# Performance work log

Hardware: AMD Instinct MI355X
Metric: run time of the kernel (lower is better)

## Reference

```python
"""One inference step (prompt group + sample group) of a hybrid conditioned decoder trunk.

Per layer (pre-RMSNorm, adaLN shift/scale/gate from conditioning c, plain residual adds):
  h = h + 1/2 * gate1 * SwiGLU_1(mod(rmsnorm(h)))
  h = h + gate_m * W_out( concat[ ConvModuleGroup, MultiScalePoolGroup ] (W_in mod(rmsnorm(h))) )
  h = h + 1/2 * gate2 * SwiGLU_2(mod(rmsnorm(h)))
final RMSNorm.

Token mixers share ONE input projection W_in (D_MODEL -> 2*D_CONV + D_POOL) and ONE output
projection W_out (D_MIX -> D_MODEL):
  A (Conformer conv module, D_CONV channels = 8 heads x 64): GLU -> causal depthwise conv (width 31)
    -> LayerNorm over the D_CONV channels -> swish; the W_out rows of this group are its second
    pointwise projection.
  B (multi-scale pooling, D_POOL channels = 4 groups x 128): trailing mean over 2/4/8/16 positions
    (cumulative-sum form, mean over available positions) minus the token, per-group linear map,
    per-channel scale.

Inputs:
  x_prompt (BATCH, SEQ, D_MODEL), x_sample (DEC_BATCH, DEC_SEQ, D_MODEL)
  state_conv (DEPTH, DEC_BATCH, CONV_WIDTH-1, D_CONV): last 30 GLU outputs (depthwise-conv inputs)
  state_pool (DEPTH, DEC_BATCH, POOL_MAX-1, D_POOL): last 15 pooling-mixer inputs
  c_prompt (BATCH, D_MODEL), c_sample (DEC_BATCH, D_MODEL), then weights (leading DEPTH axis).
Outputs (tuple):
  y_prompt (BATCH, SEQ, D_MODEL)
  y_sample (DEC_BATCH, DEC_SEQ, D_MODEL)
  new_state_conv_prompt (DEPTH, BATCH, CONV_WIDTH-1, D_CONV)
  new_state_pool_prompt (DEPTH, BATCH, POOL_MAX-1, D_POOL)
  new_state_conv_sample (DEPTH, DEC_BATCH, CONV_WIDTH-1, D_CONV)
  new_state_pool_sample (DEPTH, DEC_BATCH, POOL_MAX-1, D_POOL)
"""
import jax, jax.numpy as jnp
from jax import lax

D_MODEL = 1024
BATCH = 8
SEQ = 2048
DEPTH = 1
DEC_BATCH = 128
DEC_SEQ = 8
PAST_LEN = 16384

D_MIX = D_MODEL
D_CONV = D_MIX // 2
D_POOL = D_MIX - D_CONV
CONV_WIDTH = 31
POOL_WINDOWS = (2, 4, 8, 16)
POOL_GROUPS = len(POOL_WINDOWS)
POOL_GROUP_DIM = D_POOL // POOL_GROUPS
POOL_MAX = max(POOL_WINDOWS)
D_FF = 2816
N_MOD = 9
HALF = 0.5
EPS = 1e-6


def _rmsnorm(x, g):
    xf = x.astype(jnp.float32)
    y = xf * lax.rsqrt(jnp.mean(xf * xf, axis=-1, keepdims=True) + EPS)
    return (y * g.astype(jnp.float32)).astype(x.dtype)


def _layernorm(x, g, b):
    xf = x.astype(jnp.float32)
    mu = jnp.mean(xf, axis=-1, keepdims=True)
    var = jnp.mean(jnp.square(xf - mu), axis=-1, keepdims=True)
    y = (xf - mu) * lax.rsqrt(var + EPS)
    return (y * g.astype(jnp.float32) + b.astype(jnp.float32)).astype(x.dtype)


def _swiglu(x, w_up, w_down):
    gu = x @ w_up
    g, u = jnp.split(gu, 2, axis=-1)
    return (jax.nn.silu(g) * u) @ w_down


def _depthwise_causal_conv(u_ext, w_dw, b_dw):
    c = u_ext.shape[-1]
    out = lax.conv_general_dilated(
        u_ext, w_dw[:, None, :], window_strides=(1,), padding='VALID',
        dimension_numbers=('NWC', 'WIO', 'NWC'), feature_group_count=c)
    return out + b_dw


def _pool_mix(u_ext, pos0, w_pool, pool_scale):
    bsz, text, _ = u_ext.shape
    t = text - (POOL_MAX - 1)
    uf = u_ext.astype(jnp.float32)
    s0 = jnp.concatenate([jnp.zeros((bsz, 1, D_POOL), jnp.float32), jnp.cumsum(uf, axis=1)], axis=1)
    pos = pos0 + jnp.arange(t, dtype=jnp.int32)
    u_cur = uf[:, POOL_MAX - 1:]
    outs = []
    for gi, w in enumerate(POOL_WINDOWS):
        sl = slice(gi * POOL_GROUP_DIM, (gi + 1) * POOL_GROUP_DIM)
        win_sum = s0[:, POOL_MAX:POOL_MAX + t, sl] - s0[:, POOL_MAX - w:POOL_MAX - w + t, sl]
        count = jnp.minimum(pos + 1, w).astype(jnp.float32)[None, :, None]
        outs.append(win_sum / count - u_cur[:, :, sl])
    pooled = jnp.stack(outs, axis=2).astype(u_ext.dtype)
    mixed = jnp.einsum('btgc,gcd->btgd', pooled, w_pool)
    return mixed.reshape(bsz, t, D_POOL) * pool_scale


def _layer(x, c, conv_prev, pool_prev, pos0,
           w_ada, b_ada, g_ffn1, w_ffn1_up, w_ffn1_down, g_mix, w_in, w_dw, b_dw,
           ln_g, ln_b, w_pool, pool_scale, w_out, g_ffn2, w_ffn2_up, w_ffn2_down):
    bsz = x.shape[0]
    mod = (jax.nn.silu(c) @ w_ada + b_ada).reshape(bsz, N_MOD, 1, D_MODEL)
    sh1, sc1, gt1 = mod[:, 0], mod[:, 1], mod[:, 2]
    shm, scm, gtm = mod[:, 3], mod[:, 4], mod[:, 5]
    sh2, sc2, gt2 = mod[:, 6], mod[:, 7], mod[:, 8]

    x = x + HALF * gt1 * _swiglu(_rmsnorm(x, g_ffn1) * (1 + sc1) + sh1, w_ffn1_up, w_ffn1_down)

    hm = _rmsnorm(x, g_mix) * (1 + scm) + shm
    proj = hm @ w_in
    a = proj[..., :D_CONV]
    g = proj[..., D_CONV:2 * D_CONV]
    u_pool = proj[..., 2 * D_CONV:]
    u_conv = a * jax.nn.sigmoid(g)
    conv_ext = jnp.concatenate([conv_prev, u_conv], axis=1)
    v = _depthwise_causal_conv(conv_ext, w_dw, b_dw)
    v = jax.nn.silu(_layernorm(v, ln_g, ln_b))
    pool_ext = jnp.concatenate([pool_prev, u_pool], axis=1)
    p = _pool_mix(pool_ext, pos0, w_pool, pool_scale)
    mix = jnp.concatenate([v, p], axis=-1) @ w_out
    x = x + gtm * mix

    x = x + HALF * gt2 * _swiglu(_rmsnorm(x, g_ffn2) * (1 + sc2) + sh2, w_ffn2_up, w_ffn2_down)
    return x, conv_ext[:, -(CONV_WIDTH - 1):], pool_ext[:, -(POOL_MAX - 1):]


def setup_inputs(seed: int = 0) -> dict:
    key = jax.random.key(seed)
    ks = jax.random.split(key, 26)

    def nrm(k, shape, scale=1.0):
        return jax.random.normal(k, shape, jnp.float32) * scale

    def gain(k, shape):
        return 1.0 + nrm(k, shape, 0.05)

    return {
        "x_prompt": nrm(ks[0], (BATCH, SEQ, D_MODEL)),
        "x_sample": nrm(ks[1], (DEC_BATCH, DEC_SEQ, D_MODEL)),
        "state_conv": nrm(ks[2], (DEPTH, DEC_BATCH, CONV_WIDTH - 1, D_CONV), 0.5),
        "state_pool": nrm(ks[3], (DEPTH, DEC_BATCH, POOL_MAX - 1, D_POOL)),
        "c_prompt": nrm(ks[4], (BATCH, D_MODEL)),
        "c_sample": nrm(ks[5], (DEC_BATCH, D_MODEL)),
        "w_ada": nrm(ks[6], (DEPTH, D_MODEL, N_MOD * D_MODEL), 0.02),
        "b_ada": nrm(ks[7], (DEPTH, N_MOD * D_MODEL), 0.01),
        "g_ffn1": gain(ks[8], (DEPTH, D_MODEL)),
        "w_ffn1_up": nrm(ks[9], (DEPTH, D_MODEL, 2 * D_FF), D_MODEL ** -0.5),
        "w_ffn1_down": nrm(ks[10], (DEPTH, D_FF, D_MODEL), D_FF ** -0.5),
        "g_mix": gain(ks[11], (DEPTH, D_MODEL)),
        "w_in": nrm(ks[12], (DEPTH, D_MODEL, 2 * D_CONV + D_POOL), D_MODEL ** -0.5),
        "w_dw": nrm(ks[13], (DEPTH, CONV_WIDTH, D_CONV), CONV_WIDTH ** -0.5),
        "b_dw": nrm(ks[14], (DEPTH, D_CONV), 0.01),
        "ln_g": gain(ks[15], (DEPTH, D_CONV)),
        "ln_b": nrm(ks[16], (DEPTH, D_CONV), 0.01),
        "w_pool": nrm(ks[17], (DEPTH, POOL_GROUPS, POOL_GROUP_DIM, POOL_GROUP_DIM), POOL_GROUP_DIM ** -0.5),
        "pool_scale": gain(ks[18], (DEPTH, D_POOL)),
        "w_out": nrm(ks[19], (DEPTH, D_MIX, D_MODEL), D_MIX ** -0.5),
        "g_ffn2": gain(ks[20], (DEPTH, D_MODEL)),
        "w_ffn2_up": nrm(ks[21], (DEPTH, D_MODEL, 2 * D_FF), D_MODEL ** -0.5),
        "w_ffn2_down": nrm(ks[22], (DEPTH, D_FF, D_MODEL), D_FF ** -0.5),
        "g_final": gain(ks[23], (D_MODEL,)),
    }


def reference(x_prompt, x_sample, state_conv, state_pool, c_prompt, c_sample,
              w_ada, b_ada, g_ffn1, w_ffn1_up, w_ffn1_down, g_mix, w_in, w_dw, b_dw,
              ln_g, ln_b, w_pool, pool_scale, w_out, g_ffn2, w_ffn2_up, w_ffn2_down, g_final):
    h_p, h_s = x_prompt, x_sample
    conv_p, pool_p, conv_s, pool_s = [], [], [], []
    for l in range(DEPTH):
        params = (w_ada[l], b_ada[l], g_ffn1[l], w_ffn1_up[l], w_ffn1_down[l], g_mix[l], w_in[l],
                  w_dw[l], b_dw[l], ln_g[l], ln_b[l], w_pool[l], pool_scale[l], w_out[l],
                  g_ffn2[l], w_ffn2_up[l], w_ffn2_down[l])
        bp = h_p.shape[0]
        zero_conv = jnp.zeros((bp, CONV_WIDTH - 1, D_CONV), h_p.dtype)
        zero_pool = jnp.zeros((bp, POOL_MAX - 1, D_POOL), h_p.dtype)
        h_p, cp, pp = _layer(h_p, c_prompt, zero_conv, zero_pool, 0, *params)
        h_s, cs, ps = _layer(h_s, c_sample, state_conv[l], state_pool[l], PAST_LEN, *params)
        conv_p.append(cp)
        pool_p.append(pp)
        conv_s.append(cs)
        pool_s.append(ps)
    y_prompt = _rmsnorm(h_p, g_final)
    y_sample = _rmsnorm(h_s, g_final)
    return (y_prompt, y_sample, jnp.stack(conv_p), jnp.stack(pool_p), jnp.stack(conv_s), jnp.stack(pool_s))
```

## Files before the change

kernel.hip:

```cpp
#include <hip/hip_runtime.h>
#include <hip/hip_cooperative_groups.h>
#include <cstdio>
#include <cstdint>
namespace cg = cooperative_groups;
#define MK_MULTI_LAUNCH 0
namespace pg8 {
#define PG8_LAS __attribute__((address_space(3)))
typedef unsigned short bf16_t;
typedef short bf16x8 __attribute__((ext_vector_type(8)));
typedef float f32x4 __attribute__((ext_vector_type(4)));
typedef unsigned u32x4 __attribute__((ext_vector_type(4)));
constexpr int BM = 256, BK = 64, HALF = 128, HTB = HALF * BK * 2  , STAGE_BYTES = 8 * HTB, NXCD = 8, WGM = 8;

__host__ __device__ __forceinline__ int lds_byte(int r, int c) { const int st = (r >> 4) * 2 + (c >> 5), rr = r & 15, cc = c & 31, ob = rr * 64 + cc * 2; return st * 1024 + (ob ^ (((ob >> 9) & 1) << 5)); }
__host__ __device__ __forceinline__ void stage_rc(int b, int& R, int& C) { const int st = b / 1024, sb = b % 1024, swz = sb ^ (((sb >> 9) & 1) << 5); R = (st >> 1) * 16 + swz / 64; C = (st & 1) * 32 + (swz % 64) / 2; }
__host__ __device__ __forceinline__ int perm32(int rho) { const int n = rho >> 4, i = rho & 15; return 8 * (i >> 2) + 4 * n + (i & 3); }

struct Unit { int pm, pn; };
struct Gemm { const bf16_t* A; const bf16_t* Bt; int M, N, K; };

struct StaticOrder {
    int nM, nN, nwg, G, c;
    __host__ __device__ void init(int M, int N, int G_, int c_) { nM = M / BM; nN = N / BM; nwg = nM * nN; G = G_; c = c_; }
    __host__ __device__ bool next(int i, Unit& u) const {
// ... 104 lines not shown
    const char* cA = (const char*)g.A + (size_t)cur.pm * tstep; const char* cB = (const char*)g.Bt + (size_t)cur.pn * tstep;
    S.a_ready(cur);
    if constexpr (SP2) {
        PG8_STAGE(PG8_SB(0, 0), cB, voffB); PG8_STAGE(PG8_SB(0, 1), cB + hstep, voffB); PG8_STAGE(PG8_SA(0, 0), cA, voffA); PG8_STAGE(PG8_SA(0, 1), cA + hstep, voffA);
        if (wr == 1) PG8_BAR;
        PG8_WAIT_V(2); PG8_BAR;
        PG8_STAGE(PG8_SB(1, 0), cB + kstep, voffB); PG8_STAGE(PG8_SA(1, 0), cA + kstep, voffA); PG8_STAGE(PG8_SB(1, 1), cB + hstep + kstep, voffB);
        PG8_WAIT_V(6); PG8_BAR;
    } else {
        PG8_STAGE(PG8_SB(0, 0), cB, voffB); PG8_STAGE(PG8_SA(0, 0), cA, voffA); PG8_STAGE(PG8_SB(0, 1), cB + hstep, voffB); PG8_STAGE(PG8_SA(0, 1), cA + hstep, voffA);
        if (wr == 1) PG8_BAR;
        PG8_WAIT_V(4); PG8_BAR;
        PG8_STAGE(PG8_SB(1, 0), cB + kstep, voffB); PG8_STAGE(PG8_SA(1, 0), cA + kstep, voffA); PG8_STAGE(PG8_SB(1, 1), cB + hstep + kstep, voffB);
        PG8_WAIT_V(6); PG8_BAR;
    }
    for (;;) {
        const bool has_next = S.next(ui + 1, nxt);
        const char* nA = has_next ? (const char*)g.A + (size_t)nxt.pm * tstep : cA; const char* nB = has_next ? (const char*)g.Bt + (size_t)nxt.pn * tstep : cB;
        for (int t = 0; t < nt; t += 2) {
            const bool last = (t == nt - 2);
            const char* a1 = cA + (size_t)(t + 1) * kstep;
            const char* a2 = last ? nA : cA + (size_t)(t + 2) * kstep; const char* b2 = last ? nB : cB + (size_t)(t + 2) * kstep;
            const char* a3 = a2 + kstep; const char* b3 = b2 + kstep;
            if (last && has_next) S.a_ready(nxt);
            if constexpr (SP2) {
            PG8_LDB(B0, 0, 0); PG8_LDB(B1, 0, 1); PG8_SCHED; PG8_LDA(At, 0, 0); PG8_STAGE(PG8_SA(1, 1), a1 + hstep, voffA);
            PG8_WAIT_V(8); PG8_WAIT_L(0); PG8_BAR; PG8_MMA(0, 0, At, B0); PG8_MMA(0, 1, At, B1); PG8_BAR; PG8_SCHED;
            PG8_LDA(At, 0, 1); PG8_STAGE(PG8_SB(0, 0), b2, voffB); PG8_STAGE(PG8_SB(0, 1), b2 + hstep, voffB); PG8_STAGE(PG8_SA(0, 0), a2, voffA);
            PG8_WAIT_V(8); PG8_WAIT_L(0); PG8_BAR; PG8_MMA(1, 0, At, B0); PG8_MMA(1, 1, At, B1); PG8_BAR; PG8_SCHED;
            PG8_LDB(B0, 1, 0); PG8_LDB(B1, 1, 1); PG8_SCHED; PG8_LDA(At, 1, 0); PG8_STAGE(PG8_SA(0, 1), a2 + hstep, voffA);
            PG8_WAIT_V(8); PG8_WAIT_L(0); PG8_BAR; PG8_MMA(0, 0, At, B0); PG8_MMA(0, 1, At, B1); PG8_BAR; PG8_SCHED;
            PG8_LDA(At, 1, 1); PG8_STAGE(PG8_SB(1, 0), b3, voffB); PG8_STAGE(PG8_SB(1, 1), b3 + hstep, voffB); PG8_STAGE(PG8_SA(1, 0), a3, voffA);
            PG8_WAIT_V(8); PG8_WAIT_L(0); PG8_BAR; PG8_MMA(1, 0, At, B0); PG8_MMA(1, 1, At, B1); PG8_BAR; PG8_SCHED;
            } else {
            PG8_LDB(B0, 0, 0); PG8_SCHED; PG8_LDA(At, 0, 0); PG8_STAGE(PG8_SA(1, 1), a1 + hstep, voffA);
            PG8_WAIT_L(8); PG8_BAR; PG8_WAIT_L(0); PG8_MMA(0, 0, At, B0); PG8_BAR; PG8_SCHED;
            PG8_LDB(B1, 0, 1); PG8_STAGE(PG8_SB(0, 0), b2, voffB);
            PG8_BAR; PG8_WAIT_L(0); PG8_MMA(0, 1, At, B1); PG8_BAR;
            PG8_LDA(At, 0, 1); PG8_STAGE(PG8_SA(0, 0), a2, voffA);
            PG8_BAR; PG8_WAIT_L(0); PG8_MMA(1, 0, At, B0); PG8_BAR; PG8_SCHED;
            PG8_STAGE(PG8_SB(0, 1), b2 + hstep, voffB);
            PG8_WAIT_V(6); PG8_BAR; PG8_MMA(1, 1, At, B1); PG8_BAR;
            PG8_LDB(B0, 1, 0); PG8_SCHED; PG8_LDA(At, 1, 0); PG8_STAGE(PG8_SA(0, 1), a2 + hstep, voffA);
            PG8_WAIT_L(8); PG8_BAR; PG8_WAIT_L(0); PG8_MMA(0, 0, At, B0); PG8_BAR; PG8_SCHED;
            PG8_LDB(B1, 1, 1); PG8_STAGE(PG8_SB(1, 0), b3, voffB);
            PG8_BAR; PG8_WAIT_L(0); PG8_MMA(0, 1, At, B1); PG8_BAR;
            PG8_LDA(At, 1, 1); PG8_STAGE(PG8_SA(1, 0), a3, voffA);
            PG8_BAR; PG8_WAIT_L(0); PG8_MMA(1, 0, At, B0); PG8_BAR; PG8_SCHED;
            PG8_STAGE(PG8_SB(1, 1), b3 + hstep, voffB);
            PG8_WAIT_V(6); PG8_BAR; PG8_MMA(1, 1, At, B1); PG8_BAR;
            }
        }
        if constexpr (ALIGN_EPI) { if (wr == 0) PG8_BAR; }
        if constexpr (!Epi::AFTER_DRAIN) { E(acc, cur, wr, wc, fr, fq); S.done(cur); }
        if (!has_next) break;
#pragma unroll
        for (int a = 0; a < 2; ++a)
#pragma unroll
            for (int b = 0; b < 2; ++b)
#pragma unroll
                for (int m = 0; m < 4; ++m)
#pragma unroll
                    for (int n = 0; n < 2; ++n) acc[a][b][m][n] = (f32x4){0.f, 0.f, 0.f, 0.f};
        cur = nxt; cA = nA; cB = nB; ++ui;
        if constexpr (ALIGN_EPI) { if (wr == 1) PG8_BAR; }
    }
    PG8_WAIT_V(0);
    if constexpr (!ALIGN_EPI) { if (wr == 0) PG8_BAR; }
    PG8_BAR;
    if constexpr (Epi::AFTER_DRAIN) { E.fused(acc, cur, wr, wc, fr, fq, lds, wid, lane); S.done(cur); }
#undef PG8_SA
#undef PG8_SB
#undef PG8_STAGE
#undef PG8_LDA
#undef PG8_LDB
#undef PG8_MMA
#undef PG8_WAIT_V
#undef PG8_WAIT_L
#undef PG8_BAR
#undef PG8_SCHED
}
}

#ifndef MK_MULTI_LAUNCH
#define MK_MULTI_LAUNCH 0
#endif
#define LAS __attribute__((address_space(3)))
typedef unsigned short bf16;
typedef float f32x4 __attribute__((ext_vector_type(4)));
typedef unsigned v4u __attribute__((ext_vector_type(4)));
typedef unsigned v2u __attribute__((ext_vector_type(2)));
typedef short bf16x8 __attribute__((ext_vector_type(8)));

constexpr int D = 1024, NP = 16384  , NS = 1024  , M = NP + NS, SEQ = 2048, DSEQ = 8, NBP = 8, NBS = 128, NB = NBP + NBS;
constexpr int FF = 2816, DC = 512, DP = 512, CW = 31, PM = 16, NMOD = 9, MODN = NMOD * D;
constexpr float EPS = 1e-6f;
constexpr size_t O_Y = 0, O_NSCP = (size_t)M * D, O_NSPP = O_NSCP + (size_t)NBP * 30 * DC, O_NSCS = O_NSPP + (size_t)NBP * 15 * DP, O_NSPS = O_NSCS + (size_t)NBS * 30 * DC;
constexpr size_t MiB = 1u << 20;
constexpr size_t WS_MOD = 1 * MiB;
constexpr size_t WS_WUP1 = 6 * MiB;
constexpr size_t WS_WDN1 = 17 * MiB;
constexpr size_t WS_WIN = 23 * MiB;
constexpr size_t WS_WOUT = 26 * MiB;
constexpr size_t WS_WUP2 = 28 * MiB;
constexpr size_t WS_WDN2 = 39 * MiB;
constexpr size_t WS_WADA = 45 * MiB;
constexpr size_t WS_SC = 63 * MiB;
constexpr size_t WS_A = 64 * MiB;
constexpr size_t WS_ACT = 98 * MiB;
constexpr size_t WS_END = 192 * MiB;
constexpr int LDS_BYTES = 147456;
constexpr int BAR_LDS_OFF = 131072 + 256;

__device__ __forceinline__ unsigned f2bf(float f) { unsigned u = __builtin_bit_cast(unsigned, f); return (u + 0x7fffu + ((u >> 16) & 1u)) >> 16; }
__device__ __forceinline__ unsigned pk2(float lo, float hi) { return f2bf(lo) | (f2bf(hi) << 16); }
__device__ __forceinline__ float bf2f(bf16 b) { return __builtin_bit_cast(float, (unsigned)b << 16); }
__device__ __forceinline__ float wave_sum(float v) {
#pragma unroll
    for (int o = 1; o < 64; o <<= 1) v += __shfl_xor(v, o);
    return v;
}
#define LDS_WAIT() asm volatile("s_waitcnt lgkmcnt(0)" ::: "memory")
#define XB_TMO      128
#define XB_XCNT(j)  (256  + 64 * (j))
#define XB_XSUB(j)  (1280 + 64 * (j))
#define XB_XGEN(j)  (2304 + 64 * (j))
#define XB_TOP      3328
#define XB_TOPGEN   3392
#define XCD_BAR_WORDS 3456
#define XB_SPIN_CAP (1u << 18)

__device__ __forceinline__ unsigned xb_ld(unsigned* p)              { return __hip_atomic_load(p, __ATOMIC_RELAXED, __HIP_MEMORY_SCOPE_AGENT); }
__device__ __forceinline__ unsigned xb_add(unsigned* p, unsigned v) { return __hip_atomic_fetch_add(p, v, __ATOMIC_RELAXED, __HIP_MEMORY_SCOPE_AGENT); }
__device__ __forceinline__ unsigned xb_xcc_id() { return (unsigned)__builtin_amdgcn_s_getreg((3 << 11) | 20) & 0xFu; }
#define XB_SPIN(cond, bar) do { unsigned _sp = 0; while (cond) { __builtin_amdgcn_s_sleep(1); \
    if ((++_sp & 255u) == 0u) { if (xb_ld(&(bar)[XB_TMO])) break; if (_sp > XB_SPIN_CAP) { atomicAdd(&(bar)[XB_TMO], 1u); break; } } } } while (0)

struct XcdBarrier {
    unsigned* bar; unsigned x;
    volatile LAS unsigned* st;
};

__device__ __forceinline__ XcdBarrier xcd_barrier_post(unsigned* bar, volatile LAS unsigned* st) {
    XcdBarrier b; b.bar = bar; b.x = xb_xcc_id(); b.st = st;
    if (threadIdx.x == 0) (void)xb_add(&bar[XB_XCNT(b.x)], 1u);
    return b;
}
__device__ __forceinline__ void xcd_barrier_complete(unsigned* bar, unsigned x, unsigned& nloc, unsigned& nx) {
    const unsigned G = gridDim.x * gridDim.y * gridDim.z;
    unsigned sum, cnt, mine, sp = 0u;
    for (;;) {
        sum = 0u; cnt = 0u; mine = 0u;
#pragma unroll
        for (unsigned j = 0; j < 16; ++j) { const unsigned c = xb_ld(&bar[XB_XCNT(j)]); sum += c; cnt += (c > 0u) ? 1u : 0u; mine = (j == x) ? c : mine; }
        if (sum == G) break;
        __builtin_amdgcn_s_sleep(1);
        if ((++sp & 255u) == 0u) { if (xb_ld(&bar[XB_TMO])) break; if (sp > XB_SPIN_CAP) { atomicAdd(&bar[XB_TMO], 1u); break; } }
    }
    nloc = mine > 0u ? mine : 1u; nx = cnt > 0u ? cnt : 1u;
}

__device__ __forceinline__ void xcd_barrier(const XcdBarrier& b) {
    asm volatile("s_waitcnt vmcnt(0)" ::: "memory");
    __syncthreads();
    if (threadIdx.x == 0) {
        unsigned* bar = b.bar;
// ... 53 lines not shown
            transpose_item(a.in[l ? I_WDN2 : I_WDN1], D, (bf16*)(ws + (l ? WS_WDN2 : WS_WDN1)), FF, kb * 64, nb * 32, nb * 32, scr, lane); continue; } r -= 2 * I_DN;
        if (r < I_IN) { const int nblk = 1536 / 32, kb = r / nblk, nb = r % nblk, n0 = nb * 32;
            transpose_item(a.in[I_WIN], 1536, (bf16*)(ws + WS_WIN), D, kb * 64, n0, n0 < 1024 ? pair_row(n0, 512) : n0, scr, lane); continue; } r -= I_IN;
        { const int nblk = D / 32, kb = r / nblk, nb = r % nblk; transpose_item(a.in[I_WOUT], D, (bf16*)(ws + WS_WOUT), D, kb * 64, nb * 32, nb * 32, scr, lane); }
    }
    const int gt = blockIdx.x * 512 + tid, NGT = G * 512;
    for (int i = gt; i < 144 * D / 4; i += NGT) { const int row = i / (D / 4), c4 = i % (D / 4);
        f32x4 v = (f32x4){0.f, 0.f, 0.f, 0.f};
        if (row < NBP) v = *(const f32x4*)(a.in[I_CP] + (size_t)row * D + c4 * 4); else if (row < NB) v = *(const f32x4*)(a.in[I_CS] + (size_t)(row - NBP) * D + c4 * 4);
        v2u o; o.x = pk2(v[0] * pg8::sigmoid_f(v[0]), v[1] * pg8::sigmoid_f(v[1])); o.y = pk2(v[2] * pg8::sigmoid_f(v[2]), v[3] * pg8::sigmoid_f(v[3]));
        *(v2u*)((bf16*)(ws + WS_SC) + (size_t)row * D + c4 * 4) = o; }
    for (int it = gt; it < 1024 * 64; it += NGT) { const int n = it & 1023, gc = it >> 10, g = gc >> 4, c8 = gc & 15;
        float acc[8];
#pragma unroll
        for (int i = 0; i < 8; ++i) acc[i] = 0.f;
        const float* wo = a.in[I_WOUT] + (size_t)(512 + 128 * g) * D + n; const float* ps = a.in[I_PSCALE] + 128 * g; const float* wp = a.in[I_WPOOL] + (size_t)(g * 128 + c8 * 8) * 128;
#pragma unroll 4
        for (int d = 0; d < 128; ++d) { const float w = wo[(size_t)d * D] * ps[d];
#pragma unroll
            for (int i = 0; i < 8; ++i) acc[i] = __builtin_fmaf(wp[i * 128 + d], w, acc[i]); }
        v4u o; o.x = pk2(acc[0], acc[1]); o.y = pk2(acc[2], acc[3]); o.z = pk2(acc[4], acc[5]); o.w = pk2(acc[6], acc[7]);
        *(v4u*)((bf16*)(ws + WS_WOUT) + (size_t)n * D + 512 + 128 * g + c8 * 8) = o; }
}

__device__ __forceinline__ void p1_mod(const Args& a, int G) {
    const int tid = threadIdx.x, lane = tid & 63, wave = __builtin_amdgcn_readfirstlane(tid >> 6), fr = lane & 15, fq = lane >> 4;
    const bf16* Wt = (const bf16*)(a.ws + WS_WADA); const bf16* SC = (const bf16*)(a.ws + WS_SC); float* mod = (float*)(a.ws + WS_MOD);
    const int gw = blockIdx.x * 8 + wave, NGW = G * 8;
    for (int item = gw; item < (MODN / 16) * 3; item += NGW) {
        const int nt = item / 3, bg = item % 3, n0 = nt * 16, b0 = bg * 48;
        f32x4 acc[3];
#pragma unroll
        for (int i = 0; i < 3; ++i) acc[i] = (f32x4){0.f, 0.f, 0.f, 0.f};
        const bf16* wp = Wt + (size_t)(n0 + fr) * D + fq * 8; const bf16* sp = SC + (size_t)(b0 + fr) * D + fq * 8;
#pragma unroll 4
        for (int ks = 0; ks < D / 32; ++ks) { const bf16x8 wf = *(const bf16x8*)(wp + ks * 32);
#pragma unroll
            for (int i = 0; i < 3; ++i) { const bf16x8 sf = *(const bf16x8*)(sp + (size_t)i * 16 * D + ks * 32); acc[i] = __builtin_amdgcn_mfma_f32_16x16x32_bf16(wf, sf, acc[i], 0, 0, 0); } }
        const int n = n0 + 4 * fq, slot = n >> 10, col = n & 1023, kind = slot % 3;
        const f32x4 bias = *(const f32x4*)(a.in[I_BADA] + n);
        f32x4 gv = (f32x4){1.f, 1.f, 1.f, 1.f};
        if (kind == 1) gv = *(const f32x4*)(a.in[slot == 1 ? I_G1 : (slot == 4 ? I_GM : I_G2)] + col);
        const float gs = (slot == 2 || slot == 8) ? 0.5f : 1.0f;
#pragma unroll
        for (int i = 0; i < 3; ++i) { const int b = b0 + 16 * i + fr; f32x4 v = acc[i] + bias;
            if (kind == 1) v = gv * (v + 1.0f); else if (kind == 2) v = v * gs;
            if (b < NB) *(f32x4*)(mod + (size_t)b * MODN + n) = v; }
    }
}

template <bool FROM_X> __device__ __forceinline__ void norm_phase(const Args& a, int G, int slot_shift) {
    const int tid = threadIdx.x, lane = tid & 63, wave = __builtin_amdgcn_readfirstlane(tid >> 6);
    const float* mod = (const float*)(a.ws + WS_MOD); bf16* A = (bf16*)(a.ws + WS_A);
    const int gw = blockIdx.x * 8 + wave, NGW = G * 8;
    for (int row = gw; row < M; row += NGW) {
        const float* src = FROM_X ? (row < NP ? a.in[I_XP] + (size_t)row * D : a.in[I_XS] + (size_t)(row - NP) * D) : a.out + (size_t)row * D;
        const f32x4* xr = (const f32x4*)src + lane;
        f32x4 v[4]; float s = 0.f;
#pragma unroll
        for (int j = 0; j < 4; ++j) { v[j] = xr[64 * j]; s += (v[j].x * v[j].x + v[j].y * v[j].y) + (v[j].z * v[j].z + v[j].w * v[j].w); }
        const float r = 1.0f / sqrtf(wave_sum(s) * (1.0f / D) + EPS);
        const float* mrow = mod + (size_t)pg8::mod_row(row) * MODN + (size_t)slot_shift * D;
        const f32x4* sh = (const f32x4*)mrow + lane; const f32x4* cs = (const f32x4*)(mrow + D) + lane;
        v2u* o8 = (v2u*)(A + (size_t)row * D) + lane;
#pragma unroll
        for (int j = 0; j < 4; ++j) { const f32x4 c = cs[64 * j], h = sh[64 * j]; const f32x4 y = v[j] * r * c + h; v2u o; o.x = pk2(y.x, y.y); o.y = pk2(y.z, y.w); o8[64 * j] = o; }
    }
}
__device__ __forceinline__ void final_norm_phase(const Args& a, int G) {
    const int tid = threadIdx.x, lane = tid & 63, wave = __builtin_amdgcn_readfirstlane(tid >> 6);
    const int gw = blockIdx.x * 8 + wave, NGW = G * 8;
    const f32x4* gf = (const f32x4*)a.in[I_GF] + lane;
    for (int row = gw; row < M; row += NGW) {
        f32x4* xr = (f32x4*)(a.out + (size_t)row * D) + lane;
        f32x4 v[4]; float s = 0.f;
#pragma unroll
        for (int j = 0; j < 4; ++j) { v[j] = xr[64 * j]; s += (v[j].x * v[j].x + v[j].y * v[j].y) + (v[j].z * v[j].z + v[j].w * v[j].w); }
        const float r = 1.0f / sqrtf(wave_sum(s) * (1.0f / D) + EPS);
#pragma unroll
        for (int j = 0; j < 4; ++j) xr[64 * j] = v[j] * r * gf[64 * j];
    }
}

__device__ __forceinline__ void mixer_phase(const Args& a, LAS unsigned char* lds, int G) {
    const int tid = threadIdx.x, lane = tid & 63, wave = __builtin_amdgcn_readfirstlane(tid >> 6), c = tid;
    const bf16* U = (const bf16*)(a.ws + WS_ACT); bf16* A = (bf16*)(a.ws + WS_A);
    LAS float* vbuf = (LAS float*)lds;
    float wdw[CW];
#pragma unroll
    for (int k = 0; k < CW; ++k) wdw[k] = a.in[I_WDW][k * DC + c];
    const float bdw = a.in[I_BDW][c];
    const int gi = c >> 7, win = 2 << gi;
    for (int uidx = blockIdx.x; uidx < M / 8; uidx += G) {
        const bool prompt = uidx < NP / 8;
        const int b = prompt ? uidx / (SEQ / 8) : uidx - NP / 8, t0 = prompt ? (uidx % (SEQ / 8)) * 8 : 0, row0 = prompt ? b * SEQ + t0 : NP + b * 8;
        float in[38];
        if (prompt) {
#pragma unroll
            for (int i = 0; i < 38; ++i) in[i] = (t0 - 30 + i >= 0) ? bf2f(U[(size_t)(row0 - 30 + i) * D + c]) : 0.f;
        } else {
            const float* st = a.in[I_SCONV] + (size_t)b * 30 * DC + c;
#pragma unroll
            for (int i = 0; i < 30; ++i) in[i] = st[i * DC];
#pragma unroll
            for (int i = 30; i < 38; ++i) in[i] = bf2f(U[(size_t)(row0 + i - 30) * D + c]);
        }
#pragma unroll
        for (int tt = 0; tt < 8; ++tt) { float s = bdw;
#pragma unroll
            for (int k = 0; k < CW; ++k) s = __builtin_fmaf(wdw[k], in[tt + k], s);
            vbuf[tt * DC + c] = s; }
        if (prompt) { if (t0 + 8 > SEQ - 30) {
#pragma unroll
                for (int tt = 0; tt < 8; ++tt) if (t0 + tt >= SEQ - 30) a.out[O_NSCP + (size_t)(b * 30 + t0 + tt - (SEQ - 30)) * DC + c] = in[30 + tt]; }
        } else { float* o = a.out + O_NSCS + (size_t)b * 30 * DC + c;
#pragma unroll
            for (int e = 8; e < 38; ++e) o[(e - 8) * DC] = in[e]; }
        float pin[23];
        if (prompt) {
#pragma unroll
            for (int i = 0; i < 23; ++i) pin[i] = (t0 - 15 + i >= 0) ? bf2f(U[(size_t)(row0 - 15 + i) * D + DC + c]) : 0.f;
        } else {
            const float* st = a.in[I_SPOOL] + (size_t)b * 15 * DP + c;
#pragma unroll
            for (int i = 0; i < 15; ++i) pin[i] = st[i * DP];
#pragma unroll
            for (int i = 15; i < 23; ++i) pin[i] = bf2f(U[(size_t)(row0 + i - 15) * D + DC + c]);
        }
#pragma unroll
        for (int tt = 0; tt < 8; ++tt) { const float cur = pin[15 + tt];
            const float s2 = cur + pin[14 + tt], s4 = s2 + (pin[13 + tt] + pin[12 + tt]), s8 = s4 + ((pin[11 + tt] + pin[10 + tt]) + (pin[9 + tt] + pin[8 + tt]));
            const float s16 = s8 + (((pin[7 + tt] + pin[6 + tt]) + (pin[5 + tt] + pin[4 + tt])) + ((pin[3 + tt] + pin[2 + tt]) + (pin[1 + tt] + pin[0 + tt])));
            const float s = gi == 0 ? s2 : (gi == 1 ? s4 : (gi == 2 ? s8 : s16));
            const int cnt = prompt ? (t0 + tt + 1 < win ? t0 + tt + 1 : win) : win;
            A[(size_t)(row0 + tt) * D + DC + c] = (bf16)f2bf(s / (float)cnt - cur); }
        if (prompt) { if (t0 + 8 > SEQ - 15) {
#pragma unroll
                for (int tt = 0; tt < 8; ++tt) if (t0 + tt >= SEQ - 15) a.out[O_NSPP + (size_t)(b * 15 + t0 + tt - (SEQ - 15)) * DP + c] = pin[15 + tt]; }
        } else { float* o = a.out + O_NSPS + (size_t)b * 15 * DP + c;
#pragma unroll
            for (int e = 8; e < 23; ++e) o[(e - 8) * DP] = pin[e]; }
        LDS_WAIT(); __syncthreads();
        { const LAS float* vr = vbuf + wave * DC + lane * 8; const f32x4 x0 = *(const LAS f32x4*)vr, x1 = *(const LAS f32x4*)(vr + 4);
            const float mean = wave_sum((x0.x + x0.y) + (x0.z + x0.w) + (x1.x + x1.y) + (x1.z + x1.w)) * (1.0f / DC);
            const f32x4 d0 = x0 - mean, d1 = x1 - mean;
            const float var = wave_sum((d0.x * d0.x + d0.y * d0.y) + (d0.z * d0.z + d0.w * d0.w) + (d1.x * d1.x + d1.y * d1.y) + (d1.z * d1.z + d1.w * d1.w)) * (1.0f / DC);
            const float rstd = 1.0f / sqrtf(var + EPS);
            const f32x4 g0 = *(const f32x4*)(a.in[I_LNG] + lane * 8), g1 = *(const f32x4*)(a.in[I_LNG] + lane * 8 + 4), b0 = *(const f32x4*)(a.in[I_LNB] + lane * 8), b1 = *(const f32x4*)(a.in[I_LNB] + lane * 8 + 4);
            f32x4 y0 = d0 * rstd * g0 + b0, y1 = d1 * rstd * g1 + b1;
#pragma unroll
            for (int j = 0; j < 4; ++j) { y0[j] = y0[j] * pg8::sigmoid_f(y0[j]); y1[j] = y1[j] * pg8::sigmoid_f(y1[j]); }
            v4u o; o.x = pk2(y0.x, y0.y); o.y = pk2(y0.z, y0.w); o.z = pk2(y1.x, y1.y); o.w = pk2(y1.z, y1.w);
            *(v4u*)(A + (size_t)(row0 + wave) * D + lane * 8) = o; }
        LDS_WAIT(); __syncthreads();
    }
}

constexpr int N_PHASES = 13;
__global__ void __launch_bounds__(512, 2) fwd_megakernel(Args args) {
    extern __shared__ __attribute__((aligned(16))) unsigned char lds_raw[];
    LAS unsigned char* lds = (LAS unsigned char*)lds_raw;
    const int G = gridDim.x, lo = args.ph_lo, hi = args.ph_hi;
    unsigned char* ws = args.ws;
    float* mod = (float*)(ws + WS_MOD);
    bf16* Abuf = (bf16*)(ws + WS_A); bf16* ACT = (bf16*)(ws + WS_ACT);
#define IN(k) (lo <= (k) && (k) < hi)
    volatile LAS unsigned* bst = (volatile LAS unsigned*)(lds + BAR_LDS_OFF);
    if (threadIdx.x < 4) bst[threadIdx.x] = 0u;
    __syncthreads();
    XcdBarrier bar; bar.bar = (unsigned*)ws; bar.x = 0; bar.st = nullptr;
    if (!MK_MULTI_LAUNCH) bar = xcd_barrier_post((unsigned*)ws, bst);
    if (hi > N_PHASES) cg::this_grid().sync();
#if MK_MULTI_LAUNCH
#define SEAM(k) do { } while (0)
#else
#define SEAM(k) do { if (IN(k) && IN((k) + 1)) xcd_barrier(bar); } while (0)
#endif
    if (IN(0)) { p0_prologue(args, lds, G); } SEAM(0);
    if (IN(1)) { p1_mod(args, G); } SEAM(1);
    if (IN(2)) { norm_phase<true>(args, G, 0); } SEAM(2);
    if (IN(3)) { pg8::Gemm g{Abuf, (const bf16*)(ws + WS_WUP1), M, 2 * FF, D}; pg8::StaticOrder S; S.init(M, 2 * FF, G, (int)blockIdx.x);
        pg8::EpiGate<0> E{ACT, FF}; pg8::gemm_phase<pg8::EpiGate<0>, pg8::StaticOrder, true, true>(lds, g, S, E); } SEAM(3);
    if (IN(4)) { pg8::Gemm g{ACT, (const bf16*)(ws + WS_WDN1), M, D, FF}; pg8::StaticOrder S; S.init(M, D, G, (int)blockIdx.x);
        pg8::EpiResid<true> E{args.in[I_XP], args.in[I_XS], args.out, mod + 2 * D}; pg8::gemm_phase<pg8::EpiResid<true>, pg8::StaticOrder, true, true>(lds, g, S, E); } SEAM(4);
    if (IN(5)) { norm_phase<false>(args, G, 3); } SEAM(5);
    if (IN(6)) { pg8::Gemm g{Abuf, (const bf16*)(ws + WS_WIN), M, 1536, D}; pg8::StaticOrder S; S.init(M, 1536, G, (int)blockIdx.x);
        pg8::EpiGate<1> E{ACT, D}; pg8::gemm_phase<pg8::EpiGate<1>, pg8::StaticOrder, true, true>(lds, g, S, E); } SEAM(6);
    if (IN(7)) { mixer_phase(args, lds, G); } SEAM(7);
    if (IN(8)) { pg8::Gemm g{Abuf, (const bf16*)(ws + WS_WOUT), M, D, D}; pg8::StaticOrder S; S.init(M, D, G, (int)blockIdx.x);
        pg8::EpiResid<false> E{nullptr, nullptr, args.out, mod + 5 * D}; pg8::gemm_phase<pg8::EpiResid<false>, pg8::StaticOrder, true, true>(lds, g, S, E); } SEAM(8);
    if (IN(9)) { norm_phase<false>(args, G, 6); } SEAM(9);
    if (IN(10)) { pg8::Gemm g{Abuf, (const bf16*)(ws + WS_WUP2), M, 2 * FF, D}; pg8::StaticOrder S; S.init(M, 2 * FF, G, (int)blockIdx.x);
        pg8::EpiGate<0> E{ACT, FF}; pg8::gemm_phase<pg8::EpiGate<0>, pg8::StaticOrder, true, true>(lds, g, S, E); } SEAM(10);
    if (IN(11)) { pg8::Gemm g{ACT, (const bf16*)(ws + WS_WDN2), M, D, FF}; pg8::StaticOrder S; S.init(M, D, G, (int)blockIdx.x);
        pg8::EpiResid<false> E{nullptr, nullptr, args.out, mod + 8 * D}; pg8::gemm_phase<pg8::EpiResid<false>, pg8::StaticOrder, true, true>(lds, g, S, E); } SEAM(11);
    if (IN(12)) { final_norm_phase(args, G); }
#undef IN
#undef SEAM
}

extern "C" void kernel_launch(void* const* d_in, const int* in_sizes, int n_in, void* d_out, int out_size, void* d_ws, size_t ws_size, hipStream_t stream) {
    static int grid = 0;
    if (grid == 0) {
        if (n_in != 24 || ws_size < WS_END) { fprintf(stderr, "kernel_launch: unexpected n_in %d / ws %zu\n", n_in, ws_size); grid = -1; return; }
        int dev = 0, cus = 0, per_cu = 0;
        (void)hipGetDevice(&dev); (void)hipDeviceGetAttribute(&cus, hipDeviceAttributeMultiprocessorCount, dev);
        if (hipFuncSetAttribute((const void*)fwd_megakernel, hipFuncAttributeMaxDynamicSharedMemorySize, LDS_BYTES) != hipSuccess) { fprintf(stderr, "kernel_launch: hipFuncSetAttribute failed\n"); grid = -1; return; }
        if (hipOccupancyMaxActiveBlocksPerMultiprocessor(&per_cu, (const void*)fwd_megakernel, 512, LDS_BYTES) != hipSuccess || per_cu < 1) { fprintf(stderr, "kernel_launch: occupancy query says %d blocks/CU\n", per_cu); per_cu = 1; (void)hipGetLastError(); }
        grid = cus;
        if (grid <= 0) grid = 256;
    }
    if (grid < 0) return;
    Args a{};
    for (int i = 0; i < 24; ++i) a.in[i] = (const float*)d_in[i];
    a.out = (float*)d_out; a.ws = (unsigned char*)d_ws;
#if MK_MULTI_LAUNCH
    for (int ph = 0; ph < N_PHASES; ++ph) { a.ph_lo = ph; a.ph_hi = ph + 1; hipLaunchKernelGGL(fwd_megakernel, dim3(grid), dim3(512), LDS_BYTES, stream, a); }
#else
    a.ph_lo = 0; a.ph_hi = N_PHASES;
    if (hipMemsetAsync(d_ws, 0, 16384, stream) != hipSuccess) { fprintf(stderr, "kernel_launch: memset of the barrier words failed\n"); return; }
    void* kargs[] = {&a};
    hipError_t e = hipLaunchCooperativeKernel((const void*)fwd_megakernel, dim3(grid), dim3(512), kargs, LDS_BYTES, stream);
    if (e != hipSuccess) fprintf(stderr, "kernel_launch: cooperative launch failed: %s (grid %d)\n", hipGetErrorString(e), grid);
#endif
}
```

Before: 1.138 ms.

## Stage mixer inputs through LDS with 16-row units and register prefetch

The mixer phase now processes 16-token units. Each unit's conv and pool input rows, including the halo, are loaded into registers with vectorized 16-byte global loads, written into LDS, and the next unit is prefetched while the current one computes. The per-channel scalar global bf16 loads become LDS reads, and neighbouring units no longer reload overlapping halo rows. This costs more LDS, more registers for the prefetch buffers, and a different work decomposition. A PROBE_DUP macro to repeat phases is also added but defaults to 0.

```diff
diff --git a/kernel.hip b/kernel.hip
--- a/kernel.hip
+++ b/kernel.hip
@@ -210,6 +210,9 @@
 }
 }
 
+#ifndef PROBE_DUP
+#define PROBE_DUP 0
+#endif
 #ifndef MK_MULTI_LAUNCH
 #define MK_MULTI_LAUNCH 0
 #endif
@@ -429,79 +432,112 @@
     }
 }
 
+constexpr int MIX_CONV_ROWS = 46, MIX_POOL_ROWS = 31, MIX_POOL_OFF = MIX_CONV_ROWS * 1024, MIX_V_OFF = MIX_POOL_OFF + MIX_POOL_ROWS * 1024, MIX_NU = NS / 16 + NP / 16;
+#define MIX_DECODE(u_, prompt_, b_, t0_, row0_) const bool prompt_ = (u_) >= NS / 16; const int b_ = prompt_ ? ((u_) - NS / 16) / (SEQ / 16) : (u_) * 2, t0_ = prompt_ ? (((u_) - NS / 16) % (SEQ / 16)) * 16 : 0, row0_ = prompt_ ? b_ * SEQ + t0_ : NP + (u_) * 16
+#define MIX_LOAD(u_) do { MIX_DECODE(u_, p_, bb_, tt0_, r0_); (void)p_; (void)bb_; (void)tt0_; \
+        _Pragma("unroll") for (int k = 0; k < 6; ++k) { const int q = tid + 512 * k; if (q < MIX_CONV_ROWS * 64) pc[k] = *(const v4u*)(U + (long)(r0_ - 30 + (q >> 6)) * D + (q & 63) * 8); } \
+        _Pragma("unroll") for (int k = 0; k < 4; ++k) { const int q = tid + 512 * k; if (q < MIX_POOL_ROWS * 64) pp[k] = *(const v4u*)(U + (long)(r0_ - 15 + (q >> 6)) * D + DC + (q & 63) * 8); } } while (0)
 __device__ __forceinline__ void mixer_phase(const Args& a, LAS unsigned char* lds, int G) {
     const int tid = threadIdx.x, lane = tid & 63, wave = __builtin_amdgcn_readfirstlane(tid >> 6), c = tid;
     const bf16* U = (const bf16*)(a.ws + WS_ACT); bf16* A = (bf16*)(a.ws + WS_A);
-    LAS float* vbuf = (LAS float*)lds;
+    LAS bf16* convT = (LAS bf16*)lds; LAS bf16* poolT = (LAS bf16*)(lds + MIX_POOL_OFF); LAS float* vbuf = (LAS float*)(lds + MIX_V_OFF);
     float wdw[CW];
 #pragma unroll
     for (int k = 0; k < CW; ++k) wdw[k] = a.in[I_WDW][k * DC + c];
     const float bdw = a.in[I_BDW][c];
     const int gi = c >> 7, win = 2 << gi;
-    for (int uidx = blockIdx.x; uidx < M / 8; uidx += G) {
-        const bool prompt = uidx < NP / 8;
-        const int b = prompt ? uidx / (SEQ / 8) : uidx - NP / 8, t0 = prompt ? (uidx % (SEQ / 8)) * 8 : 0, row0 = prompt ? b * SEQ + t0 : NP + b * 8;
-        float in[38];
-        if (prompt) {
-#pragma unroll
-            for (int i = 0; i < 38; ++i) in[i] = (t0 - 30 + i >= 0) ? bf2f(U[(size_t)(row0 - 30 + i) * D + c]) : 0.f;
-        } else {
-            const float* st = a.in[I_SCONV] + (size_t)b * 30 * DC + c;
-#pragma unroll
-            for (int i = 0; i < 30; ++i) in[i] = st[i * DC];
-#pragma unroll
-            for (int i = 30; i < 38; ++i) in[i] = bf2f(U[(size_t)(row0 + i - 30) * D + c]);
+    v4u pc[6], pp[4];
+    int uidx = blockIdx.x;
+    if (uidx < MIX_NU) MIX_LOAD(uidx);
+    for (; uidx < MIX_NU; uidx += G) {
+#pragma unroll
+        for (int k = 0; k < 6; ++k) { const int q = tid + 512 * k; if (q < MIX_CONV_ROWS * 64) *(LAS v4u*)(convT + (q >> 6) * 512 + (q & 63) * 8) = pc[k]; }
+#pragma unroll
+        for (int k = 0; k < 4; ++k) { const int q = tid + 512 * k; if (q < MIX_POOL_ROWS * 64) *(LAS v4u*)(poolT + (q >> 6) * 512 + (q & 63) * 8) = pp[k]; }
+        LDS_WAIT(); __syncthreads();
+        if (uidx + G < MIX_NU) MIX_LOAD(uidx + G);
+        MIX_DECODE(uidx, prompt, b0, t0, row0);
+#pragma unroll 1
+        for (int g = 0; g < 2; ++g) {
+            const int tb = t0 + g * 8, b = prompt ? b0 : b0 + g;
+            float in[38];
+            { const LAS bf16* tp = convT + (g * 8) * 512 + c;
+                if (prompt) {
+                    if (tb >= 30) {
+#pragma unroll
+                        for (int i = 0; i < 38; ++i) in[i] = bf2f(tp[i * 512]);
+                    } else {
+#pragma unroll
+                        for (int i = 0; i < 38; ++i) { const float x = bf2f(tp[i * 512]); in[i] = (tb - 30 + i >= 0) ? x : 0.f; }
+                    }
+                } else {
+                    const float* st = a.in[I_SCONV] + (size_t)b * 30 * DC + c;
+#pragma unroll
+                    for (int i = 0; i < 30; ++i) in[i] = st[i * DC];
+#pragma unroll
+                    for (int i = 30; i < 38; ++i) in[i] = bf2f(tp[i * 512]);
+                } }
+#pragma unroll
+            for (int tt = 0; tt < 8; ++tt) { float s = bdw;
+#pragma unroll
+                for (int k = 0; k < CW; ++k) s = __builtin_fmaf(wdw[k], in[tt + k], s);
+                vbuf[(g * 8 + tt) * DC + c] = s; }
+            if (prompt) { if (tb + 8 > SEQ - 30) {
+#pragma unroll
+                    for (int tt = 0; tt < 8; ++tt) if (tb + tt >= SEQ - 30) a.out[O_NSCP + (size_t)(b * 30 + tb + tt - (SEQ - 30)) * DC + c] = in[30 + tt]; }
+            } else { float* o = a.out + O_NSCS + (size_t)b * 30 * DC + c;
+#pragma unroll
+                for (int e = 8; e < 38; ++e) o[(e - 8) * DC] = in[e]; }
+            float pin[23];
+            { const LAS bf16* tp = poolT + (g * 8) * 512 + c;
+                if (prompt) {
+                    if (tb >= 15) {
+#pragma unroll
+                        for (int i = 0; i < 23; ++i) pin[i] = bf2f(tp[i * 512]);
+                    } else {
+#pragma unroll
+                        for (int i = 0; i < 23; ++i) { const float x = bf2f(tp[i * 512]); pin[i] = (tb - 15 + i >= 0) ? x : 0.f; }
+                    }
+                } else {
+                    const float* st = a.in[I_SPOOL] + (size_t)b * 15 * DP + c;
+#pragma unroll
+                    for (int i = 0; i < 15; ++i) pin[i] = st[i * DP];
+#pragma unroll
+                    for (int i = 15; i < 23; ++i) pin[i] = bf2f(tp[i * 512]);
+                } }
+#pragma unroll
+            for (int tt = 0; tt < 8; ++tt) { const float cur = pin[15 + tt];
+                const float s2 = cur + pin[14 + tt], s4 = s2 + (pin[13 + tt] + pin[12 + tt]), s8 = s4 + ((pin[11 + tt] + pin[10 + tt]) + (pin[9 + tt] + pin[8 + tt]));
+                const float s16 = s8 + (((pin[7 + tt] + pin[6 + tt]) + (pin[5 + tt] + pin[4 + tt])) + ((pin[3 + tt] + pin[2 + tt]) + (pin[1 + tt] + pin[0 + tt])));
+                const float s = gi == 0 ? s2 : (gi == 1 ? s4 : (gi == 2 ? s8 : s16));
+                const int cnt = prompt ? (tb + tt + 1 < win ? tb + tt + 1 : win) : win;
+                A[(size_t)(row0 + g * 8 + tt) * D + DC + c] = (bf16)f2bf(s / (float)cnt - cur); }
+            if (prompt) { if (tb + 8 > SEQ - 15) {
+#pragma unroll
+                    for (int tt = 0; tt < 8; ++tt) if (tb + tt >= SEQ - 15) a.out[O_NSPP + (size_t)(b * 15 + tb + tt - (SEQ - 15)) * DP + c] = pin[15 + tt]; }
+            } else { float* o = a.out + O_NSPS + (size_t)b * 15 * DP + c;
+#pragma unroll
+                for (int e = 8; e < 23; ++e) o[(e - 8) * DP] = pin[e]; }
         }
-#pragma unroll
-        for (int tt = 0; tt < 8; ++tt) { float s = bdw;
-#pragma unroll
-            for (int k = 0; k < CW; ++k) s = __builtin_fmaf(wdw[k], in[tt + k], s);
-            vbuf[tt * DC + c] = s; }
-        if (prompt) { if (t0 + 8 > SEQ - 30) {
-#pragma unroll
-                for (int tt = 0; tt < 8; ++tt) if (t0 + tt >= SEQ - 30) a.out[O_NSCP + (size_t)(b * 30 + t0 + tt - (SEQ - 30)) * DC + c] = in[30 + tt]; }
-        } else { float* o = a.out + O_NSCS + (size_t)b * 30 * DC + c;
-#pragma unroll
-            for (int e = 8; e < 38; ++e) o[(e - 8) * DC] = in[e]; }
-        float pin[23];
-        if (prompt) {
-#pragma unroll
-            for (int i = 0; i < 23; ++i) pin[i] = (t0 - 15 + i >= 0) ? bf2f(U[(size_t)(row0 - 15 + i) * D + DC + c]) : 0.f;
-        } else {
-            const float* st = a.in[I_SPOOL] + (size_t)b * 15 * DP + c;
-#pragma unroll
-            for (int i = 0; i < 15; ++i) pin[i] = st[i * DP];
-#pragma unroll
-            for (int i = 15; i < 23; ++i) pin[i] = bf2f(U[(size_t)(row0 + i - 15) * D + DC + c]);
-        }
-#pragma unroll
-        for (int tt = 0; tt < 8; ++tt) { const float cur = pin[15 + tt];
-            const float s2 = cur + pin[14 + tt], s4 = s2 + (pin[13 + tt] + pin[12 + tt]), s8 = s4 + ((pin[11 + tt] + pin[10 + tt]) + (pin[9 + tt] + pin[8 + tt]));
-            const float s16 = s8 + (((pin[7 + tt] + pin[6 + tt]) + (pin[5 + tt] + pin[4 + tt])) + ((pin[3 + tt] + pin[2 + tt]) + (pin[1 + tt] + pin[0 + tt])));
-            const float s = gi == 0 ? s2 : (gi == 1 ? s4 : (gi == 2 ? s8 : s16));
-            const int cnt = prompt ? (t0 + tt + 1 < win ? t0 + tt + 1 : win) : win;
-            A[(size_t)(row0 + tt) * D + DC + c] = (bf16)f2bf(s / (float)cnt - cur); }
-        if (prompt) { if (t0 + 8 > SEQ - 15) {
-#pragma unroll
-                for (int tt = 0; tt < 8; ++tt) if (t0 + tt >= SEQ - 15) a.out[O_NSPP + (size_t)(b * 15 + t0 + tt - (SEQ - 15)) * DP + c] = pin[15 + tt]; }
-        } else { float* o = a.out + O_NSPS + (size_t)b * 15 * DP + c;
-#pragma unroll
-            for (int e = 8; e < 23; ++e) o[(e - 8) * DP] = pin[e]; }
         LDS_WAIT(); __syncthreads();
-        { const LAS float* vr = vbuf + wave * DC + lane * 8; const f32x4 x0 = *(const LAS f32x4*)vr, x1 = *(const LAS f32x4*)(vr + 4);
+#pragma unroll
+        for (int h = 0; h < 2; ++h) { const int tk = wave + 8 * h;
+            const LAS float* vr = vbuf + tk * DC + lane * 8; const f32x4 x0 = *(const LAS f32x4*)vr, x1 = *(const LAS f32x4*)(vr + 4);
             const float mean = wave_sum((x0.x + x0.y) + (x0.z + x0.w) + (x1.x + x1.y) + (x1.z + x1.w)) * (1.0f / DC);
             const f32x4 d0 = x0 - mean, d1 = x1 - mean;
             const float var = wave_sum((d0.x * d0.x + d0.y * d0.y) + (d0.z * d0.z + d0.w * d0.w) + (d1.x * d1.x + d1.y * d1.y) + (d1.z * d1.z + d1.w * d1.w)) * (1.0f / DC);
             const float rstd = 1.0f / sqrtf(var + EPS);
-            const f32x4 g0 = *(const f32x4*)(a.in[I_LNG] + lane * 8), g1 = *(const f32x4*)(a.in[I_LNG] + lane * 8 + 4), b0 = *(const f32x4*)(a.in[I_LNB] + lane * 8), b1 = *(const f32x4*)(a.in[I_LNB] + lane * 8 + 4);
-            f32x4 y0 = d0 * rstd * g0 + b0, y1 = d1 * rstd * g1 + b1;
+            const f32x4 g0 = *(const f32x4*)(a.in[I_LNG] + lane * 8), g1 = *(const f32x4*)(a.in[I_LNG] + lane * 8 + 4), b0v = *(const f32x4*)(a.in[I_LNB] + lane * 8), b1v = *(const f32x4*)(a.in[I_LNB] + lane * 8 + 4);
+            f32x4 y0 = d0 * rstd * g0 + b0v, y1 = d1 * rstd * g1 + b1v;
 #pragma unroll
             for (int j = 0; j < 4; ++j) { y0[j] = y0[j] * pg8::sigmoid_f(y0[j]); y1[j] = y1[j] * pg8::sigmoid_f(y1[j]); }
             v4u o; o.x = pk2(y0.x, y0.y); o.y = pk2(y0.z, y0.w); o.z = pk2(y1.x, y1.y); o.w = pk2(y1.z, y1.w);
-            *(v4u*)(A + (size_t)(row0 + wave) * D + lane * 8) = o; }
+            *(v4u*)(A + (size_t)(row0 + tk) * D + lane * 8) = o; }
         LDS_WAIT(); __syncthreads();
     }
 }
+#undef MIX_LOAD
+#undef MIX_DECODE
 
 constexpr int N_PHASES = 13;
 __global__ void __launch_bounds__(512, 2) fwd_megakernel(Args args) {
@@ -523,25 +559,25 @@
 #else
 #define SEAM(k) do { if (IN(k) && IN((k) + 1)) xcd_barrier(bar); } while (0)
 #endif
-    if (IN(0)) { p0_prologue(args, lds, G); } SEAM(0);
-    if (IN(1)) { p1_mod(args, G); } SEAM(1);
-    if (IN(2)) { norm_phase<true>(args, G, 0); } SEAM(2);
-    if (IN(3)) { pg8::Gemm g{Abuf, (const bf16*)(ws + WS_WUP1), M, 2 * FF, D}; pg8::StaticOrder S; S.init(M, 2 * FF, G, (int)blockIdx.x);
+    if (IN(0)) for (int rep_ = 0; rep_ <= ((PROBE_DUP >> 0) & 1); ++rep_) { p0_prologue(args, lds, G); } SEAM(0);
+    if (IN(1)) for (int rep_ = 0; rep_ <= ((PROBE_DUP >> 1) & 1); ++rep_) { p1_mod(args, G); } SEAM(1);
+    if (IN(2)) for (int rep_ = 0; rep_ <= ((PROBE_DUP >> 2) & 1); ++rep_) { norm_phase<true>(args, G, 0); } SEAM(2);
+    if (IN(3)) for (int rep_ = 0; rep_ <= ((PROBE_DUP >> 3) & 1); ++rep_) { pg8::Gemm g{Abuf, (const bf16*)(ws + WS_WUP1), M, 2 * FF, D}; pg8::StaticOrder S; S.init(M, 2 * FF, G, (int)blockIdx.x);
         pg8::EpiGate<0> E{ACT, FF}; pg8::gemm_phase<pg8::EpiGate<0>, pg8::StaticOrder, true, true>(lds, g, S, E); } SEAM(3);
-    if (IN(4)) { pg8::Gemm g{ACT, (const bf16*)(ws + WS_WDN1), M, D, FF}; pg8::StaticOrder S; S.init(M, D, G, (int)blockIdx.x);
+    if (IN(4)) for (int rep_ = 0; rep_ <= ((PROBE_DUP >> 4) & 1); ++rep_) { pg8::Gemm g{ACT, (const bf16*)(ws + WS_WDN1), M, D, FF}; pg8::StaticOrder S; S.init(M, D, G, (int)blockIdx.x);
         pg8::EpiResid<true> E{args.in[I_XP], args.in[I_XS], args.out, mod + 2 * D}; pg8::gemm_phase<pg8::EpiResid<true>, pg8::StaticOrder, true, true>(lds, g, S, E); } SEAM(4);
-    if (IN(5)) { norm_phase<false>(args, G, 3); } SEAM(5);
-    if (IN(6)) { pg8::Gemm g{Abuf, (const bf16*)(ws + WS_WIN), M, 1536, D}; pg8::StaticOrder S; S.init(M, 1536, G, (int)blockIdx.x);
+    if (IN(5)) for (int rep_ = 0; rep_ <= ((PROBE_DUP >> 5) & 1); ++rep_) { norm_phase<false>(args, G, 3); } SEAM(5);
+    if (IN(6)) for (int rep_ = 0; rep_ <= ((PROBE_DUP >> 6) & 1); ++rep_) { pg8::Gemm g{Abuf, (const bf16*)(ws + WS_WIN), M, 1536, D}; pg8::StaticOrder S; S.init(M, 1536, G, (int)blockIdx.x);
         pg8::EpiGate<1> E{ACT, D}; pg8::gemm_phase<pg8::EpiGate<1>, pg8::StaticOrder, true, true>(lds, g, S, E); } SEAM(6);
-    if (IN(7)) { mixer_phase(args, lds, G); } SEAM(7);
-    if (IN(8)) { pg8::Gemm g{Abuf, (const bf16*)(ws + WS_WOUT), M, D, D}; pg8::StaticOrder S; S.init(M, D, G, (int)blockIdx.x);
+    if (IN(7)) for (int rep_ = 0; rep_ <= ((PROBE_DUP >> 7) & 1); ++rep_) { mixer_phase(args, lds, G); } SEAM(7);
+    if (IN(8)) for (int rep_ = 0; rep_ <= ((PROBE_DUP >> 8) & 1); ++rep_) { pg8::Gemm g{Abuf, (const bf16*)(ws + WS_WOUT), M, D, D}; pg8::StaticOrder S; S.init(M, D, G, (int)blockIdx.x);
         pg8::EpiResid<false> E{nullptr, nullptr, args.out, mod + 5 * D}; pg8::gemm_phase<pg8::EpiResid<false>, pg8::StaticOrder, true, true>(lds, g, S, E); } SEAM(8);
-    if (IN(9)) { norm_phase<false>(args, G, 6); } SEAM(9);
-    if (IN(10)) { pg8::Gemm g{Abuf, (const bf16*)(ws + WS_WUP2), M, 2 * FF, D}; pg8::StaticOrder S; S.init(M, 2 * FF, G, (int)blockIdx.x);
+    if (IN(9)) for (int rep_ = 0; rep_ <= ((PROBE_DUP >> 9) & 1); ++rep_) { norm_phase<false>(args, G, 6); } SEAM(9);
+    if (IN(10)) for (int rep_ = 0; rep_ <= ((PROBE_DUP >> 10) & 1); ++rep_) { pg8::Gemm g{Abuf, (const bf16*)(ws + WS_WUP2), M, 2 * FF, D}; pg8::StaticOrder S; S.init(M, 2 * FF, G, (int)blockIdx.x);
         pg8::EpiGate<0> E{ACT, FF}; pg8::gemm_phase<pg8::EpiGate<0>, pg8::StaticOrder, true, true>(lds, g, S, E); } SEAM(10);
-    if (IN(11)) { pg8::Gemm g{ACT, (const bf16*)(ws + WS_WDN2), M, D, FF}; pg8::StaticOrder S; S.init(M, D, G, (int)blockIdx.x);
+    if (IN(11)) for (int rep_ = 0; rep_ <= ((PROBE_DUP >> 11) & 1); ++rep_) { pg8::Gemm g{ACT, (const bf16*)(ws + WS_WDN2), M, D, FF}; pg8::StaticOrder S; S.init(M, D, G, (int)blockIdx.x);
         pg8::EpiResid<false> E{nullptr, nullptr, args.out, mod + 8 * D}; pg8::gemm_phase<pg8::EpiResid<false>, pg8::StaticOrder, true, true>(lds, g, S, E); } SEAM(11);
-    if (IN(12)) { final_norm_phase(args, G); }
+    if (IN(12)) for (int rep_ = 0; rep_ <= ((PROBE_DUP >> 12) & 1); ++rep_) { final_norm_phase(args, G); }
 #undef IN
 #undef SEAM
 }
```

Result: faster. 1.039 ms (-8.7%).
